# Performance work log

Hardware: AMD Instinct MI355X
Metric: run time of the kernel (lower is better)

## Reference

```python
"""One inference step of a 1-layer hybrid streaming encoder (chunk-causal, CHUNK=64).

Layer: adaLN-conditioned pre-RMSNorm -> ONE combined input projection whose columns are
partitioned into [Conformer-conv GLU pair | attention q | k | v | conv-branch gate | attn-branch gate]
-> two parallel mixers on the same normalised input:
  A) Conformer convolution module (GLU -> causal depthwise conv width 31 -> LayerNorm over
     channels -> swish -> pointwise projection to D_MODEL)
  B) chunk-band attention (each frame reads its own chunk and the previous 8 chunks) with
     per-head QK RMS-norm and a learned per-head bias indexed by clipped relative distance,
     projected to D_MODEL
-> per-channel sigmoid-gated merge -> ONE output projection -> adaLN-gated residual;
then adaLN-conditioned pre-RMSNorm -> SwiGLU FFN -> adaLN-gated residual.

Inputs:
  x_prompt (BATCH, SEQ, D_MODEL), x_sample (DEC_BATCH, DEC_SEQ, D_MODEL)
  c_prompt (BATCH, D_MODEL), c_sample (DEC_BATCH, D_MODEL)
  cache_conv (DEPTH, DEC_BATCH, CONV_K-1, CONV_DIM)   last 30 depthwise-conv input rows
  cache_k, cache_v (DEPTH, DEC_BATCH, L, N_HEADS, HEAD_DIM), L = min(8*CHUNK, PAST_LEN),
     K rows stored after QK-norm; cached rows are positions PAST_LEN-L .. PAST_LEN-1
  weights with a leading DEPTH axis.
Outputs (tuple):
  y_prompt (BATCH, SEQ, D_MODEL)
  y_sample (DEC_BATCH, DEC_SEQ, D_MODEL)
  conv_state_prompt (DEPTH, BATCH, CONV_K-1, CONV_DIM)     last 30 conv-input rows of the prompt
  k_state_prompt, v_state_prompt (DEPTH, BATCH, min(8*CHUNK, SEQ), N_HEADS, HEAD_DIM)
  conv_state_sample (DEPTH, DEC_BATCH, CONV_K-1, CONV_DIM)  updated rolling conv buffer
  k_new_sample, v_new_sample (DEPTH, DEC_BATCH, DEC_SEQ, N_HEADS, HEAD_DIM)  new K/V rows
"""
import math
import jax, jax.numpy as jnp
from jax import lax
import numpy as np

D_MODEL = 1024
BATCH = 2
SEQ = 16384
DEPTH = 1
DEC_BATCH = 32
DEC_SEQ = 64
PAST_LEN = 2048

CHUNK = 64
N_PREV_CHUNKS = 8
BAND_PAST = N_PREV_CHUNKS * CHUNK
BAND_LEN = BAND_PAST + CHUNK
N_HEADS = 8
HEAD_DIM = 64
ATTN_DIM = N_HEADS * HEAD_DIM
CONV_DIM = D_MODEL // 2
CONV_K = 31
MAX_REL = 128
FFN_DIM = ((8 * D_MODEL + 3 * 256 - 1) // (3 * 256)) * 256
N_IN = 2 * CONV_DIM + 3 * ATTN_DIM + 2 * D_MODEL
ATTN_SCALE = 1.0 / math.sqrt(HEAD_DIM)
NORM_EPS = 1e-6
NEG_INF = -1e30


def rms_norm(x, g):
    xf = x.astype(jnp.float32)
    y = xf * lax.rsqrt(jnp.mean(xf * xf, axis=-1, keepdims=True) + NORM_EPS)
    return (y * g.astype(jnp.float32)).astype(x.dtype)


def layer_norm(x, g, b):
    xf = x.astype(jnp.float32)
    mu = jnp.mean(xf, axis=-1, keepdims=True)
    var = jnp.mean(jnp.square(xf - mu), axis=-1, keepdims=True)
    y = (xf - mu) * lax.rsqrt(var + NORM_EPS)
    return (y * g.astype(jnp.float32) + b.astype(jnp.float32)).astype(x.dtype)


def conv_module(u, hist, w_dw, b_dw, ln_g, ln_b, w_out):
    """u: (B,T,CONV_DIM) GLU output; hist: (B,CONV_K-1,CONV_DIM) previous conv-input rows."""
    ext = jnp.concatenate([hist, u], axis=1)
    y = lax.conv_general_dilated(
        ext, w_dw[:, None, :], window_strides=(1,), padding='VALID',
        dimension_numbers=('NWC', 'WIO', 'NWC'), feature_group_count=CONV_DIM)
    y = jax.nn.silu(layer_norm(y + b_dw, ln_g, ln_b))
    return y @ w_out, ext[:, -(CONV_K - 1):]


def band_attend(q, k, v, q_pos, k_pos, rel_bias):
    """q: (B,Tq,H,Dh), k/v: (B,Tk,H,Dh); q_pos (Tq,), k_pos (Tk,) absolute positions."""
    s = jnp.einsum('bqhd,bkhd->bhqk', q, k).astype(jnp.float32) * ATTN_SCALE
    rel = jnp.clip(q_pos[:, None] - k_pos[None, :], -MAX_REL, MAX_REL) + MAX_REL
    s = s + rel_bias[:, rel].astype(jnp.float32)[None]
    qc = (q_pos // CHUNK)[:, None]
    kc = (k_pos // CHUNK)[None, :]
    mask = (k_pos[None, :] >= 0) & (kc <= qc) & (kc >= qc - N_PREV_CHUNKS)
    s = jnp.where(mask[None, None], s, NEG_INF)
    p = jax.nn.softmax(s, axis=-1).astype(v.dtype)
    return jnp.einsum('bhqk,bkhd->bqhd', p, v)


def prompt_band_attention(q, k, v, rel_bias):
    """Per-chunk attention of a full sequence (positions 0..T-1) against its 9-chunk key band."""
    B, T, H, Dh = q.shape
    nc = T // CHUNK
    pad = ((0, 0), (BAND_PAST, 0), (0, 0), (0, 0))
    kp = jnp.pad(k, pad)
    vp = jnp.pad(v, pad)
    qc = q.reshape(B, nc, CHUNK, H, Dh).swapaxes(0, 1)

    def one_chunk(args):
        qn, n = args
        start = n * CHUNK
        kb = lax.dynamic_slice_in_dim(kp, start, BAND_LEN, axis=1)
        vb = lax.dynamic_slice_in_dim(vp, start, BAND_LEN, axis=1)
        q_pos = start + jnp.arange(CHUNK, dtype=jnp.int32)
        k_pos = start - BAND_PAST + jnp.arange(BAND_LEN, dtype=jnp.int32)
        return band_attend(qn, kb, vb, q_pos, k_pos, rel_bias)

    o = lax.map(one_chunk, (qc, jnp.arange(nc, dtype=jnp.int32)))
    return o.swapaxes(0, 1).reshape(B, T, H, Dh)


def encoder_layer(x, c, conv_hist, attend, p):
    B, T, _ = x.shape
    mod = jax.nn.silu(c) @ p['w_ada'] + p['b_ada']
    sh1, sc1, gt1, sh2, sc2, gt2 = [m[:, None, :] for m in jnp.split(mod, 6, axis=-1)]

    h = rms_norm(x, p['norm1_g']) * (1 + sc1) + sh1
    z = h @ p['w_in']
    offs = np.cumsum([CONV_DIM, CONV_DIM, ATTN_DIM, ATTN_DIM, ATTN_DIM, D_MODEL])
    glu_a, glu_b, q, k, v, g_conv, g_attn = jnp.split(z, offs, axis=-1)

    u = glu_a * jax.nn.sigmoid(glu_b)
    conv_out, conv_state = conv_module(u, conv_hist, p['w_dw'], p['b_dw'],
                                       p['conv_ln_g'], p['conv_ln_b'], p['w_conv_out'])

    q = rms_norm(q.reshape(B, T, N_HEADS, HEAD_DIM), p['q_norm_g'])
    k = rms_norm(k.reshape(B, T, N_HEADS, HEAD_DIM), p['k_norm_g'])
    v = v.reshape(B, T, N_HEADS, HEAD_DIM)
    o = attend(q, k, v, p['rel_bias']).reshape(B, T, ATTN_DIM)
    attn_out = o @ p['w_attn_out']

    merged = jax.nn.sigmoid(g_conv) * conv_out + jax.nn.sigmoid(g_attn) * attn_out
    x = x + gt1 * (merged @ p['w_o'])

    h2 = rms_norm(x, p['norm2_g']) * (1 + sc2) + sh2
    gate, up = jnp.split(h2 @ p['w_ffn_in'], 2, axis=-1)
    x = x + gt2 * ((jax.nn.silu(gate) * up) @ p['w_ffn_out'])
    return x, conv_state, k, v


def setup_inputs(seed: int = 0) -> dict:
    key = jax.random.key(seed)
    ks = iter(jax.random.split(key, 32))
    f32 = jnp.float32
    cache_len = min(BAND_PAST, PAST_LEN)

    def nrm(shape, scale):
        return jax.random.normal(next(ks), shape, f32) * scale

    return {
        "x_prompt": nrm((BATCH, SEQ, D_MODEL), 1.0),
        "x_sample": nrm((DEC_BATCH, DEC_SEQ, D_MODEL), 1.0),
        "c_prompt": nrm((BATCH, D_MODEL), 1.0),
        "c_sample": nrm((DEC_BATCH, D_MODEL), 1.0),
        "cache_conv": nrm((DEPTH, DEC_BATCH, CONV_K - 1, CONV_DIM), 1.0),
        "cache_k": nrm((DEPTH, DEC_BATCH, cache_len, N_HEADS, HEAD_DIM), 1.0),
        "cache_v": nrm((DEPTH, DEC_BATCH, cache_len, N_HEADS, HEAD_DIM), 1.0),
        "norm1_g": 1.0 + nrm((DEPTH, D_MODEL), 0.02),
        "norm2_g": 1.0 + nrm((DEPTH, D_MODEL), 0.02),
        "w_ada": nrm((DEPTH, D_MODEL, 6 * D_MODEL), 0.5 * D_MODEL ** -0.5),
        "b_ada": nrm((DEPTH, 6 * D_MODEL), 0.02),
        "w_in": nrm((DEPTH, D_MODEL, N_IN), D_MODEL ** -0.5),
        "w_dw": nrm((DEPTH, CONV_K, CONV_DIM), CONV_K ** -0.5),
        "b_dw": nrm((DEPTH, CONV_DIM), 0.02),
        "conv_ln_g": 1.0 + nrm((DEPTH, CONV_DIM), 0.02),
        "conv_ln_b": nrm((DEPTH, CONV_DIM), 0.02),
        "w_conv_out": nrm((DEPTH, CONV_DIM, D_MODEL), CONV_DIM ** -0.5),
        "q_norm_g": 1.0 + nrm((DEPTH, HEAD_DIM), 0.02),
        "k_norm_g": 1.0 + nrm((DEPTH, HEAD_DIM), 0.02),
        "rel_bias": nrm((DEPTH, N_HEADS, 2 * MAX_REL + 1), 0.5),
        "w_attn_out": nrm((DEPTH, ATTN_DIM, D_MODEL), ATTN_DIM ** -0.5),
        "w_o": nrm((DEPTH, D_MODEL, D_MODEL), D_MODEL ** -0.5),
        "w_ffn_in": nrm((DEPTH, D_MODEL, 2 * FFN_DIM), D_MODEL ** -0.5),
        "w_ffn_out": nrm((DEPTH, FFN_DIM, D_MODEL), FFN_DIM ** -0.5),
    }


def reference(x_prompt, x_sample, c_prompt, c_sample, cache_conv, cache_k, cache_v,
              norm1_g, norm2_g, w_ada, b_ada, w_in, w_dw, b_dw, conv_ln_g, conv_ln_b,
              w_conv_out, q_norm_g, k_norm_g, rel_bias, w_attn_out, w_o, w_ffn_in, w_ffn_out):
    t_new = x_sample.shape[1]
    prompt_state_len = min(BAND_PAST, x_prompt.shape[1])
    xp, xs = x_prompt, x_sample
    conv_p_l, kp_l, vp_l, conv_s_l, ks_l, vs_l = [], [], [], [], [], []

    for l in range(DEPTH):
        p = {
            'norm1_g': norm1_g[l], 'norm2_g': norm2_g[l], 'w_ada': w_ada[l], 'b_ada': b_ada[l],
            'w_in': w_in[l], 'w_dw': w_dw[l], 'b_dw': b_dw[l], 'conv_ln_g': conv_ln_g[l],
            'conv_ln_b': conv_ln_b[l], 'w_conv_out': w_conv_out[l], 'q_norm_g': q_norm_g[l],
            'k_norm_g': k_norm_g[l], 'rel_bias': rel_bias[l], 'w_attn_out': w_attn_out[l],
            'w_o': w_o[l], 'w_ffn_in': w_ffn_in[l], 'w_ffn_out': w_ffn_out[l],
        }

        hist0 = jnp.zeros((xp.shape[0], CONV_K - 1, CONV_DIM), xp.dtype)
        xp, conv_p, k_p, v_p = encoder_layer(xp, c_prompt, hist0, prompt_band_attention, p)
        conv_p_l.append(conv_p)
        kp_l.append(k_p[:, -prompt_state_len:])
        vp_l.append(v_p[:, -prompt_state_len:])

        ck, cv = cache_k[l], cache_v[l]
        cache_len = ck.shape[1]

        def sample_attend(q, k, v, rb, ck=ck, cv=cv, cache_len=cache_len):
            k_all = jnp.concatenate([ck, k], axis=1)
            v_all = jnp.concatenate([cv, v], axis=1)
            q_pos = PAST_LEN + jnp.arange(t_new, dtype=jnp.int32)
            k_pos = jnp.concatenate(
                [PAST_LEN - cache_len + jnp.arange(cache_len, dtype=jnp.int32), q_pos])
            return band_attend(q, k_all, v_all, q_pos, k_pos, rb)

        xs, conv_s, k_s, v_s = encoder_layer(xs, c_sample, cache_conv[l], sample_attend, p)
        conv_s_l.append(conv_s)
        ks_l.append(k_s)
        vs_l.append(v_s)

    conv_state_prompt = jnp.stack(conv_p_l)
    k_state_prompt = jnp.stack(kp_l)
    v_state_prompt = jnp.stack(vp_l)
    conv_state_sample = jnp.stack(conv_s_l)
    k_new_sample = jnp.stack(ks_l)
    v_new_sample = jnp.stack(vs_l)
    return (xp, xs, conv_state_prompt, k_state_prompt, v_state_prompt,
            conv_state_sample, k_new_sample, v_new_sample)
```

## Files before the change

### kernel.hip

```cpp
#include <hip/hip_runtime.h>
#include <hip/hip_cooperative_groups.h>
#include <cstdio>
#include <cstdint>
namespace cg = cooperative_groups;
namespace pg8 {
#define PG8_LAS __attribute__((address_space(3)))
typedef unsigned short bf16_t;
typedef short bf16x8 __attribute__((ext_vector_type(8)));
typedef float f32x4 __attribute__((ext_vector_type(4)));
typedef unsigned u32x4 __attribute__((ext_vector_type(4)));
constexpr int BM = 256, BK = 64, HALF = 128, HTB = HALF * BK * 2  , STAGE_BYTES = 8 * HTB, NXCD = 8, WGM = 8;

__host__ __device__ __forceinline__ int lds_byte(int r, int c) { const int st = (r >> 4) * 2 + (c >> 5), rr = r & 15, cc = c & 31, ob = rr * 64 + cc * 2; return st * 1024 + (ob ^ (((ob >> 9) & 1) << 5)); }
__host__ __device__ __forceinline__ void stage_rc(int b, int& R, int& C) { const int st = b / 1024, sb = b % 1024, swz = sb ^ (((sb >> 9) & 1) << 5); R = (st >> 1) * 16 + swz / 64; C = (st & 1) * 32 + (swz % 64) / 2; }
__host__ __device__ __forceinline__ int perm32(int rho) { const int n = rho >> 4, i = rho & 15; return 8 * (i >> 2) + 4 * n + (i & 3); }

struct Unit { int pm, pn, sub; };
struct Gemm { const bf16_t* A; const bf16_t* Bt; int M, N, K; };

struct StaticOrder {
    int nM, nN, nwg, G, c;
    __host__ __device__ void init(int M, int N, int G_, int c_) { nM = M / BM; nN = N / BM; nwg = nM * nN; G = G_; c = c_; }
    __host__ __device__ void map(int L, Unit& u) const {
        int wgid = L; { const int q = nwg / NXCD, r = nwg % NXCD, xcd = wgid % NXCD, off = wgid / NXCD; wgid = (xcd < r ? xcd * (q + 1) : r * (q + 1) + (xcd - r) * q) + off; }
        const int nig = WGM * nN, gid = wgid / nig, fm = gid * WGM, gsz = (nM - fm) < WGM ? (nM - fm) : WGM;
        u.pm = fm + ((wgid % nig) % gsz); u.pn = (wgid % nig) / gsz; u.sub = -1;
    }
    __host__ __device__ bool next(int i, Unit& u) const { const long L = (long)i * G + c; if (L >= nwg) return false; map((int)L, u); return true; }
    __device__ __forceinline__ void a_ready(const Unit&) const {}
    __device__ __forceinline__ void done(const Unit&) const {}
};

struct TailOrder {
    StaticOrder so; int nfull;
    __host__ __device__ void init(int M, int N, int G_, int c_) { so.init(M, N, G_, c_); nfull = (so.nwg / G_) * G_; }
    __host__ __device__ bool next(int i, Unit& u) const {
        const long L = (long)i * so.G + so.c;
        if (L < nfull) { so.map((int)L, u); return true; }
        const long Lq = L - nfull; if (Lq >= 4L * (so.nwg - nfull)) return false;
        so.map(nfull + (int)(Lq >> 2), u); u.sub = (int)(Lq & 3); return true;
    }
    __device__ __forceinline__ void a_ready(const Unit&) const {}
    __device__ __forceinline__ void done(const Unit&) const {}
};

__device__ __forceinline__ unsigned cvt_pk_bf16(float lo, float hi) { unsigned r; asm volatile("v_cvt_pk_bf16_f32 %0, %1, %2" : "=v"(r) : "v"(lo), "v"(hi)); return r; }
typedef float f32x2 __attribute__((ext_vector_type(2)));
template <class Epi, class Sched, bool ALIGN_EPI = false, bool SP2 = false>
__device__ __forceinline__ void gemm_phase(PG8_LAS unsigned char* lds, const Gemm g, const Sched& S, const Epi& E) {
    const int tid = threadIdx.x, wid = __builtin_amdgcn_readfirstlane(tid >> 6), lane = tid & 63, wr = wid >> 2, wc = wid & 3, fr = lane & 15, fq = lane >> 4;
    const int K = g.K, nt = K / BK;
    unsigned voffA[2], voffB[2];
#pragma unroll
    for (int i = 0; i < 2; ++i) { int R, C; stage_rc(tid * 16 + i * 8192, R, C); const int Rb = Epi::PERM ? ((R & ~31) + perm32(R & 31)) : R;
        voffA[i] = (unsigned)(R * K + C) * 2u; voffB[i] = (unsigned)(Rb * K + C) * 2u; }
    const size_t kstep = (size_t)(BK * 2);
    const size_t hstep = (size_t)HALF * K * 2;
    const size_t tstep = 2 * hstep;
    const unsigned ldsw = (unsigned)wid * 1024u;
    const int aoff = lds_byte(wr * 64 + fr, fq * 8), boff = lds_byte(wc * 32 + fr, fq * 8);
#define PG8_SA(b, h) (((b) * 2 + (h)) * HTB)
#define PG8_SB(b, h) ((4 + (b) * 2 + (h)) * HTB)
#define PG8_STAGE(bufoff, gbase, voff) do { _Pragma("unroll") for (int _i = 0; _i < 2; ++_i) \
        __builtin_amdgcn_global_load_lds((const unsigned*)((const char*)(gbase) + (voff)[_i]), (PG8_LAS unsigned*)(lds + (bufoff) + ldsw + _i * 8192), 16, 0, 0); } while (0)
#define PG8_LDA(dst, b, h) do { _Pragma("unroll") for (int m = 0; m < 4; ++m) _Pragma("unroll") for (int k = 0; k < 2; ++k) dst[m][k] = *(const PG8_LAS bf16x8*)(lds + PG8_SA(b, h) + aoff + m * 2048 + k * 1024); } while (0)
#define PG8_LDB(dst, b, h) do { _Pragma("unroll") for (int n = 0; n < 2; ++n) _Pragma("unroll") for (int k = 0; k < 2; ++k) dst[n][k] = *(const PG8_LAS bf16x8*)(lds + PG8_SB(b, h) + boff + n * 2048 + k * 1024); } while (0)
#define PG8_MMA(ai, bj, At, Bt) do { __builtin_amdgcn_s_setprio(1); _Pragma("unroll") for (int m = 0; m < 4; ++m) _Pragma("unroll") for (int n = 0; n < 2; ++n) _Pragma("unroll") for (int k = 0; k < 2; ++k) \
        acc[ai][bj][m][n] = __builtin_amdgcn_mfma_f32_16x16x32_bf16(Bt[n][k], At[m][k], acc[ai][bj][m][n], 0, 0, 0); __builtin_amdgcn_s_setprio(0); } while (0)
#define PG8_WAIT_V(n) asm volatile("s_waitcnt vmcnt(" #n ")" ::: "memory")
#define PG8_WAIT_L(n) asm volatile("s_waitcnt lgkmcnt(" #n ")" ::: "memory")
#define PG8_BAR __builtin_amdgcn_s_barrier()
#define PG8_SCHED __builtin_amdgcn_sched_barrier(0)
    Unit cur, nxt; int ui = 0;
    if (!S.next(0, cur)) return;
    f32x4 acc[2][2][4][2];
#pragma unroll
    for (int a = 0; a < 2; ++a)
#pragma unroll
        for (int b = 0; b < 2; ++b)
#pragma unroll
            for (int m = 0; m < 4; ++m)
#pragma unroll
                for (int n = 0; n < 2; ++n) acc[a][b][m][n] = (f32x4){0.f, 0.f, 0.f, 0.f};
    bf16x8 At[4][2], B0[2][2], B1[2][2];
#define PG8_AOFF(u) ((u).sub >= 2 ? hstep : (size_t)0)
#define PG8_BOFF(u) (((u).sub >= 0 && ((u).sub & 1)) ? hstep : (size_t)0)
    const char* cA = (const char*)g.A + (size_t)cur.pm * tstep + PG8_AOFF(cur); const char* cB = (const char*)g.Bt + (size_t)cur.pn * tstep + PG8_BOFF(cur);
    S.a_ready(cur);
    if constexpr (SP2) {
        PG8_STAGE(PG8_SB(0, 0), cB, voffB); PG8_STAGE(PG8_SB(0, 1), cB + hstep, voffB); PG8_STAGE(PG8_SA(0, 0), cA, voffA); PG8_STAGE(PG8_SA(0, 1), cA + hstep, voffA);
        if (wr == 1) PG8_BAR;
        PG8_WAIT_V(2); PG8_BAR;
        PG8_STAGE(PG8_SB(1, 0), cB + kstep, voffB); PG8_STAGE(PG8_SA(1, 0), cA + kstep, voffA); PG8_STAGE(PG8_SB(1, 1), cB + hstep + kstep, voffB);
        PG8_WAIT_V(6); PG8_BAR;
    } else {
        PG8_STAGE(PG8_SB(0, 0), cB, voffB); PG8_STAGE(PG8_SA(0, 0), cA, voffA); PG8_STAGE(PG8_SB(0, 1), cB + hstep, voffB); PG8_STAGE(PG8_SA(0, 1), cA + hstep, voffA);
        if (wr == 1) PG8_BAR;
        PG8_WAIT_V(4); PG8_BAR;
        PG8_STAGE(PG8_SB(1, 0), cB + kstep, voffB); PG8_STAGE(PG8_SA(1, 0), cA + kstep, voffA); PG8_STAGE(PG8_SB(1, 1), cB + hstep + kstep, voffB);
        PG8_WAIT_V(6); PG8_BAR;
    }
    for (;;) {
        const bool has_next = S.next(ui + 1, nxt);
        const char* nA = has_next ? (const char*)g.A + (size_t)nxt.pm * tstep + PG8_AOFF(nxt) : cA; const char* nB = has_next ? (const char*)g.Bt + (size_t)nxt.pn * tstep + PG8_BOFF(nxt) : cB;
        const bool full = cur.sub < 0;
        for (int t = 0; t < nt; t += 2) {
            const bool last = (t == nt - 2);
            const char* a1 = cA + (size_t)(t + 1) * kstep;
            const char* a2 = last ? nA : cA + (size_t)(t + 2) * kstep; const char* b2 = last ? nB : cB + (size_t)(t + 2) * kstep;
            const char* a3 = a2 + kstep; const char* b3 = b2 + kstep;
            if (last && has_next) S.a_ready(nxt);
            if constexpr (SP2) {
            PG8_LDB(B0, 0, 0); PG8_LDB(B1, 0, 1); PG8_SCHED; PG8_LDA(At, 0, 0); PG8_STAGE(PG8_SA(1, 1), a1 + hstep, voffA);
            PG8_WAIT_V(8); PG8_WAIT_L(0); PG8_BAR; PG8_MMA(0, 0, At, B0); if (full) PG8_MMA(0, 1, At, B1); PG8_BAR; PG8_SCHED;
            PG8_LDA(At, 0, 1); PG8_STAGE(PG8_SB(0, 0), b2, voffB); PG8_STAGE(PG8_SB(0, 1), b2 + hstep, voffB); PG8_STAGE(PG8_SA(0, 0), a2, voffA);
            PG8_WAIT_V(8); PG8_WAIT_L(0); PG8_BAR; if (full) { PG8_MMA(1, 0, At, B0); PG8_MMA(1, 1, At, B1); } PG8_BAR; PG8_SCHED;
            PG8_LDB(B0, 1, 0); PG8_LDB(B1, 1, 1); PG8_SCHED; PG8_LDA(At, 1, 0); PG8_STAGE(PG8_SA(0, 1), a2 + hstep, voffA);
            PG8_WAIT_V(8); PG8_WAIT_L(0); PG8_BAR; PG8_MMA(0, 0, At, B0); if (full) PG8_MMA(0, 1, At, B1); PG8_BAR; PG8_SCHED;
            PG8_LDA(At, 1, 1); PG8_STAGE(PG8_SB(1, 0), b3, voffB); PG8_STAGE(PG8_SB(1, 1), b3 + hstep, voffB); PG8_STAGE(PG8_SA(1, 0), a3, voffA);
            PG8_WAIT_V(8); PG8_WAIT_L(0); PG8_BAR; if (full) { PG8_MMA(1, 0, At, B0); PG8_MMA(1, 1, At, B1); } PG8_BAR; PG8_SCHED;
            } else {
            PG8_LDB(B0, 0, 0); PG8_SCHED; PG8_LDA(At, 0, 0); PG8_STAGE(PG8_SA(1, 1), a1 + hstep, voffA);
            PG8_WAIT_L(8); PG8_BAR; PG8_WAIT_L(0); PG8_MMA(0, 0, At, B0); PG8_BAR; PG8_SCHED;
            PG8_LDB(B1, 0, 1); PG8_STAGE(PG8_SB(0, 0), b2, voffB);
            PG8_BAR; PG8_WAIT_L(0); PG8_MMA(0, 1, At, B1); PG8_BAR;
            PG8_LDA(At, 0, 1); PG8_STAGE(PG8_SA(0, 0), a2, voffA);
            PG8_BAR; PG8_WAIT_L(0); PG8_MMA(1, 0, At, B0); PG8_BAR; PG8_SCHED;
            PG8_STAGE(PG8_SB(0, 1), b2 + hstep, voffB);
            PG8_WAIT_V(6); PG8_BAR; PG8_MMA(1, 1, At, B1); PG8_BAR;
            PG8_LDB(B0, 1, 0); PG8_SCHED; PG8_LDA(At, 1, 0); PG8_STAGE(PG8_SA(0, 1), a2 + hstep, voffA);
            PG8_WAIT_L(8); PG8_BAR; PG8_WAIT_L(0); PG8_MMA(0, 0, At, B0); PG8_BAR; PG8_SCHED;
            PG8_LDB(B1, 1, 1); PG8_STAGE(PG8_SB(1, 0), b3, voffB);
            PG8_BAR; PG8_WAIT_L(0); PG8_MMA(0, 1, At, B1); PG8_BAR;
            PG8_LDA(At, 1, 1); PG8_STAGE(PG8_SA(1, 0), a3, voffA);
            PG8_BAR; PG8_WAIT_L(0); PG8_MMA(1, 0, At, B0); PG8_BAR; PG8_SCHED;
            PG8_STAGE(PG8_SB(1, 1), b3 + hstep, voffB);
            PG8_WAIT_V(6); PG8_BAR; PG8_MMA(1, 1, At, B1); PG8_BAR;
            }
        }
        if constexpr (ALIGN_EPI) { if (wr == 0) PG8_BAR; }
        if constexpr (!Epi::AFTER_DRAIN) { E(acc, cur, wr, wc, fr, fq); S.done(cur); }
        if (!has_next) break;
        if (!E.keep_acc(cur)) {
#pragma unroll
        for (int a = 0; a < 2; ++a)
#pragma unroll
            for (int b = 0; b < 2; ++b)
#pragma unroll
                for (int m = 0; m < 4; ++m)
#pragma unroll
                    for (int n = 0; n < 2; ++n) acc[a][b][m][n] = (f32x4){0.f, 0.f, 0.f, 0.f};
        }
        cur = nxt; cA = nA; cB = nB; ++ui;
        if constexpr (ALIGN_EPI) { if (wr == 1) PG8_BAR; }
    }
    PG8_WAIT_V(0);
    if constexpr (!ALIGN_EPI) { if (wr == 0) PG8_BAR; }
    PG8_BAR;
    if constexpr (Epi::AFTER_DRAIN) { E.fused(acc, cur, wr, wc, fr, fq, lds, wid, lane); S.done(cur); }
#undef PG8_AOFF
#undef PG8_BOFF
#undef PG8_SA
#undef PG8_SB
#undef PG8_STAGE
#undef PG8_LDA
#undef PG8_LDB
#undef PG8_MMA
#undef PG8_WAIT_V
#undef PG8_WAIT_L
#undef PG8_BAR
#undef PG8_SCHED
}
}

#define LAS __attribute__((address_space(3)))
typedef unsigned short bf16_t;
typedef float f32x4 __attribute__((ext_vector_type(4)));
typedef float f32x2 __attribute__((ext_vector_type(2)));
typedef float f32x16 __attribute__((ext_vector_type(16)));
typedef short bf16x8 __attribute__((ext_vector_type(8)));
typedef short s16x4 __attribute__((ext_vector_type(4)));
typedef unsigned u32x4 __attribute__((ext_vector_type(4)));
typedef unsigned u32x2 __attribute__((ext_vector_type(2)));

constexpr int DM = 1024, TP = 16384, NBP = 2, NBS = 32, TS = 64;
constexpr int NTP = NBP * TP, NTS = NBS * TS, NTOK = NTP + NTS;
constexpr int NB = NBP + NBS;
constexpr int AD = 512, CD = 512, NHEAD = 8, HD = 64, FF = 2816, NIN = 4608, CK = 31, BANDP = 512, SKV = 576;
constexpr int NROWT = NTOK / 256;
constexpr float EPS = 1e-6f, LOG2E = 1.4426950408889634f, QSCALE = 0.125f * 1.4426950408889634f;
constexpr int NWAVES = 8, NTHREADS = 512;

constexpr size_t MiB = 1u << 20;
constexpr size_t WS_BAR = 1 * MiB + 896 * 1024  , WS_MOD = 0, WS_CVEC = 1 * MiB, WS_WC = 2 * MiB, WS_WA = 3 * MiB, WS_WO = 4 * MiB, WS_WF1 = 6 * MiB, WS_WF2 = 17 * MiB;
constexpr size_t WS_WIN = 24 * MiB, WS_H = 32 * MiB, WS_WV = 100 * MiB, WS_U = 101 * MiB, WS_Q = 135 * MiB, WS_K = 169 * MiB, WS_VT = 219 * MiB, WS_SG = 269 * MiB, WS_SS = 405 * MiB;
constexpr size_t WS_Y = 32 * MiB, WS_O = 66 * MiB, WS_M1 = 101 * MiB, WS_MG = 169 * MiB, WS_A2 = 269 * MiB, WS_X1 = 337 * MiB, WS_ACT = 32 * MiB, WS_END = 410 * MiB;
static_assert(WS_H - WS_WIN == (size_t)4096 * 1024 * 2 && WS_WV - WS_H == (size_t)NTOK * 1024 * 2, "concatenated [Win | H | Wv] tile space");
constexpr size_t OUT_Y = 0, OUT_CSP = 35651584, OUT_KSP = 35682304, OUT_VSP = 36206592, OUT_CSS = 36730880, OUT_KNS = 37222400, OUT_VNS = 38270976, OUT_END = 39319552;
constexpr int LDS_BYTES = 147456;

__device__ __forceinline__ unsigned pk2(float lo, float hi) { typedef __bf16 b2 __attribute__((ext_vector_type(2))); f32x2 v = {lo, hi}; b2 b = __builtin_convertvector(v, b2); return __builtin_bit_cast(unsigned, b); }
__device__ __forceinline__ float bf_lo(unsigned w) { return __uint_as_float(w << 16); }
__device__ __forceinline__ float bf_hi(unsigned w) { return __uint_as_float(w & 0xffff0000u); }
__device__ __forceinline__ float sigm(float x) { return __builtin_amdgcn_rcpf(1.f + __builtin_amdgcn_exp2f(-LOG2E * x)); }
__device__ __forceinline__ u32x4 pack8(f32x4 a, f32x4 b) { u32x4 w; w.x = pk2(a[0], a[1]); w.y = pk2(a[2], a[3]); w.z = pk2(b[0], b[1]); w.w = pk2(b[2], b[3]); return w; }
__device__ __forceinline__ int bid_of(int row) { return row < NTP ? (row >> 14) : NBP + ((row - NTP) >> 6); }
__device__ __forceinline__ float wave_sum(float v) {
#pragma unroll
    for (int o = 1; o < 64; o <<= 1) v += __shfl_xor(v, o);
    return v;
}
__device__ __forceinline__ float quad_sum(float v) { v += __shfl_xor(v, 16); v += __shfl_xor(v, 32); return v; }

typedef const f32x4 (&AccRef)[2][2][4][2];

struct EpiIn {
    static constexpr bool PERM = true, AFTER_DRAIN = false;
    __device__ __forceinline__ bool keep_acc(const pg8::Unit&) const { return false; }
    bf16_t *U, *Q, *K, *VT, *SG; float* out; const float *qg, *kg;
    __device__ __forceinline__ void operator()(AccRef acc, const pg8::Unit& u, int wr, int wc, int fr, int fq) const {
        if (u.pm >= 16 + NROWT) {
            const int dg0 = (u.pm - 16 - NROWT) * 256 + wr * 64 + fr, tk0 = (u.pn - 16) * 256 + wc * 32 + fq * 8;
#pragma unroll
            for (int ai = 0; ai < 2; ++ai)
#pragma unroll
                for (int m = 0; m < 4; ++m) { const int dg = dg0 + ai * 128 + m * 16;
#pragma unroll
                    for (int bj = 0; bj < 2; ++bj) { const int tok = tk0 + bj * 128; const f32x4 v0 = acc[ai][bj][m][0], v1 = acc[ai][bj][m][1]; const u32x4 w = pack8(v0, v1);
                        int kidx; float* o;
                        if (tok < NTP) { const int b = tok >> 14, t = tok & (TP - 1); kidx = tok; o = (t >= TP - BANDP) ? out + OUT_VSP + ((size_t)(b * BANDP + t - (TP - BANDP)) * AD + dg) : nullptr; }
                        else { const int ts = tok - NTP; kidx = NTP + (ts >> 6) * SKV + BANDP + (ts & 63); o = out + OUT_VNS + ((size_t)ts * AD + dg); }
                        { const int kv0 = kidx & 63; bf16_t* vp = VT + ((size_t)((kidx >> 6) * NHEAD + (dg >> 6)) * 8 + ((dg >> 5) & 1) * 4 + (kv0 >> 4)) * 512 + (dg & 31) * 8 + ((kv0 >> 3) & 1) * 4;
                          *(u32x2*)vp = (u32x2){w.x, w.y}; *(u32x2*)(vp + 256) = (u32x2){w.z, w.w}; }
                        if (o) {
#pragma unroll
                            for (int j = 0; j < 4; ++j) { o[(size_t)j * AD] = v0[j]; o[(size_t)(j + 4) * AD] = v1[j]; } }
                    } }
            return;
        }
        const int row0 = (u.pm - 16) * 256 + wr * 64 + fr, pn = u.pn, cw = wc * 32 + fq * 8;
        if (pn < 4) {
#pragma unroll
            for (int ai = 0; ai < 2; ++ai)
#pragma unroll
                for (int m = 0; m < 4; ++m) { const int row = row0 + ai * 128 + m * 16; f32x4 r0, r1;
#pragma unroll
                    for (int e = 0; e < 4; ++e) { r0[e] = acc[ai][0][m][0][e] * sigm(acc[ai][1][m][0][e]); r1[e] = acc[ai][0][m][1][e] * sigm(acc[ai][1][m][1][e]); }
                    *(u32x4*)(U + (size_t)row * CD + pn * 128 + cw) = pack8(r0, r1); }
        } else if (pn < 8) {
// ... 129 lines not shown
#pragma unroll
                for (int bj = 0; bj < 2; ++bj)
#pragma unroll
                    for (int n = 0; n < 2; ++n) { const int col = col0 + bj * 128 + n * 4; const float* mb = mod + (size_t)b1 * 6144; gt[bj][n] = *(const f32x4*)(mb + 2048 + col); gs[bj][n] = *(const f32x4*)(g2 + col) * (*(const f32x4*)(mb + 4096 + col) + 1.f); } }
#pragma unroll
            for (int mp = 0; mp < 2; ++mp) {
                f32x4 xv[2][2][2];
#pragma unroll
                for (int mm = 0; mm < 2; ++mm) { const int row = rowa + (2 * mp + mm) * 16 + fr; const float* xr = row < NTP ? xp + (size_t)row * DM : xs + (size_t)(row - NTP) * DM;
#pragma unroll
                    for (int bj = 0; bj < 2; ++bj) { if (qt && bj) break;
#pragma unroll
                        for (int n = 0; n < 2; ++n) xv[mm][bj][n] = *(const f32x4*)(xr + col0 + bj * 128 + n * 4); } }
#pragma unroll
                for (int mm = 0; mm < 2; ++mm) { const int m = 2 * mp + mm, row = rowa + m * 16 + fr;
#pragma unroll
                    for (int bj = 0; bj < 2; ++bj) { if (qt && bj) break; f32x4 x1[2]; float ss = 0.f;
#pragma unroll
                        for (int n = 0; n < 2; ++n) { x1[n] = xv[mm][bj][n] + gt[bj][n] * acc[ai][bj][m][n];
                            ss += (x1[n][0] * x1[n][0] + x1[n][1] * x1[n][1]) + (x1[n][2] * x1[n][2] + x1[n][3] * x1[n][3]); }
                        *(u32x4*)(X1 + (size_t)row * DM + col0 + bj * 128) = pack8(x1[0], x1[1]);
                        *(u32x4*)(A2 + (size_t)row * DM + col0 + bj * 128) = pack8(x1[0] * gs[bj][0], x1[1] * gs[bj][1]);
                        ss = quad_sum(ss); if (fq == 0) SS[(size_t)row * 32 + u.pn * 8 + (cq + bj) * 4 + wc] = ss; } } } }
    }
};
struct EpiFfn {
    static constexpr bool PERM = true, AFTER_DRAIN = false;
    __device__ __forceinline__ bool keep_acc(const pg8::Unit&) const { return false; }
    const float *SS, *cvec; bf16_t* ACT;
    __device__ __forceinline__ void operator()(AccRef acc, const pg8::Unit& u, int wr, int wc, int fr, int fq) const {
        const int cl = u.pn * 128 + wc * 32 + fq * 8, rowa0 = u.pm * 256 + wr * 64, b0 = bid_of(rowa0), b1 = bid_of(rowa0 + 128);
        f32x4 pt[2][4], pu[2][4];
#pragma unroll
        for (int ai = 0; ai < 2; ++ai)
#pragma unroll
            for (int m = 0; m < 4; ++m) { const float* sp = SS + (size_t)(rowa0 + ai * 128 + m * 16 + fr) * 32 + fq * 8; pt[ai][m] = *(const f32x4*)sp; pu[ai][m] = *(const f32x4*)(sp + 4); }
        const float* cb = cvec + (size_t)b0 * (2 * FF) + cl;
        f32x4 cg0 = *(const f32x4*)(cb), cg1 = *(const f32x4*)(cb + 4), cu0 = *(const f32x4*)(cb + FF), cu1 = *(const f32x4*)(cb + FF + 4);
#pragma unroll
        for (int ai = 0; ai < 2; ++ai) {
            if (ai == 1 && b1 != b0) { const float* c1 = cvec + (size_t)b1 * (2 * FF) + cl; cg0 = *(const f32x4*)(c1); cg1 = *(const f32x4*)(c1 + 4); cu0 = *(const f32x4*)(c1 + FF); cu1 = *(const f32x4*)(c1 + FF + 4); }
#pragma unroll
            for (int m = 0; m < 4; ++m) { const int row = rowa0 + ai * 128 + m * 16 + fr; const f32x4 a4 = pt[ai][m], b4 = pu[ai][m];
                const float rstd = rsqrtf(quad_sum(((a4[0] + a4[1]) + (a4[2] + a4[3])) + ((b4[0] + b4[1]) + (b4[2] + b4[3]))) * (1.f / DM) + EPS);
                const f32x4 g0 = acc[ai][0][m][0] * rstd + cg0, g1 = acc[ai][0][m][1] * rstd + cg1, u0 = acc[ai][1][m][0] * rstd + cu0, u1 = acc[ai][1][m][1] * rstd + cu1; f32x4 r0, r1;
#pragma unroll
                for (int e = 0; e < 4; ++e) { r0[e] = g0[e] * sigm(g0[e]) * u0[e]; r1[e] = g1[e] * sigm(g1[e]) * u1[e]; }
                *(u32x4*)(ACT + (size_t)row * FF + cl) = pack8(r0, r1); } }
    }
};
struct EpiOut {
    static constexpr bool PERM = true, AFTER_DRAIN = false;
    __device__ __forceinline__ bool keep_acc(const pg8::Unit&) const { return false; }
    const float* mod; const bf16_t* X1; float* Y;
    __device__ __forceinline__ void operator()(AccRef acc, const pg8::Unit& u, int wr, int wc, int fr, int fq) const {
        const bool qt = u.sub >= 0; const int roff = u.sub >= 2 ? 128 : 0, coff = (qt && (u.sub & 1)) ? 128 : 0;
        const int col0 = u.pn * 256 + coff + wc * 32 + fq * 8, rowa0 = u.pm * 256 + roff + wr * 64, b0 = bid_of(rowa0), b1 = bid_of(rowa0 + 128);
        u32x4 xw[2][4][2];
#pragma unroll
        for (int ai = 0; ai < 2; ++ai) { if (qt && ai) break;
#pragma unroll
            for (int m = 0; m < 4; ++m)
#pragma unroll
                for (int bj = 0; bj < 2; ++bj) { if (qt && bj) break; xw[ai][m][bj] = *(const u32x4*)(X1 + (size_t)(rowa0 + ai * 128 + m * 16 + fr) * DM + col0 + bj * 128); } }
        f32x4 gt[2][2];
#pragma unroll
        for (int bj = 0; bj < 2; ++bj) { if (qt && bj) break; const float* mb = mod + (size_t)b0 * 6144 + 5120 + col0 + bj * 128; gt[bj][0] = *(const f32x4*)mb; gt[bj][1] = *(const f32x4*)(mb + 4); }
#pragma unroll
        for (int ai = 0; ai < 2; ++ai) { if (qt && ai) break;
            if (ai == 1 && b1 != b0) {
#pragma unroll
                for (int bj = 0; bj < 2; ++bj) { const float* mb = mod + (size_t)b1 * 6144 + 5120 + col0 + bj * 128; gt[bj][0] = *(const f32x4*)mb; gt[bj][1] = *(const f32x4*)(mb + 4); } }
#pragma unroll
            for (int m = 0; m < 4; ++m) { const size_t ro = (size_t)(rowa0 + ai * 128 + m * 16 + fr) * DM;
#pragma unroll
                for (int bj = 0; bj < 2; ++bj) { if (qt && bj) break; const int col = col0 + bj * 128; const u32x4 w = xw[ai][m][bj];
                    *(f32x4*)(Y + ro + col) = (f32x4){bf_lo(w.x), bf_hi(w.x), bf_lo(w.y), bf_hi(w.y)} + gt[bj][0] * acc[ai][bj][m][0];
                    *(f32x4*)(Y + ro + col + 4) = (f32x4){bf_lo(w.z), bf_hi(w.z), bf_lo(w.w), bf_hi(w.w)} + gt[bj][1] * acc[ai][bj][m][1]; } } }
    }
};

__device__ __forceinline__ void tr_item(const float* W, int N, int k0, int n0, bf16_t* WT, size_t ldo, int drowA, int drowB, LAS float* scr, int lane) {
    f32x4 v[16];
    const float* wp = W + (size_t)(k0 + (lane >> 4)) * N + n0 + (lane & 15) * 4;
#pragma unroll
    for (int i = 0; i < 16; ++i) v[i] = *(const f32x4*)(wp + (size_t)(4 * i) * N);
#pragma unroll
    for (int i = 0; i < 16; ++i) { LAS float* d = scr + (4 * i + (lane >> 4)) * 65 + (lane & 15) * 4; d[0] = v[i][0]; d[1] = v[i][1]; d[2] = v[i][2]; d[3] = v[i][3]; }
    asm volatile("s_waitcnt lgkmcnt(0)" ::: "memory");
    const int c = lane & 7;
#pragma unroll
    for (int j = 0; j < 8; ++j) { const int n = (lane >> 3) + 8 * j; const LAS float* sp = scr + (8 * c) * 65 + n;
        u32x4 o; o.x = pk2(sp[0 * 65], sp[1 * 65]); o.y = pk2(sp[2 * 65], sp[3 * 65]); o.z = pk2(sp[4 * 65], sp[5 * 65]); o.w = pk2(sp[6 * 65], sp[7 * 65]);
        const int drow = (j < 4 ? drowA + n : drowB + n - 32);
        *(u32x4*)(WT + (size_t)drow * ldo + k0 + 8 * c) = o; }
    asm volatile("s_waitcnt lgkmcnt(0)" ::: "memory");
}
__device__ __forceinline__ int win_dest(int n0) {
    if (n0 < 512) return 256 * (n0 >> 7) + (n0 & 127);
    if (n0 < 1024) { const int n = n0 - 512; return 256 * (n >> 7) + 128 + (n & 127); }
    if (n0 < 2048) { const int base = n0 < 1536 ? 1024 : 1536, n = n0 - base; return base + 256 * (n >> 8) + 128 * ((n & 63) >> 5) + 32 * ((n & 255) >> 6); }
    if (n0 < 2560) return -(n0 - 2048) - 1;
    if (n0 < 3584) { const int n = n0 - 2560; return 2048 + 256 * (n >> 7) + (n & 127); }
    { const int n = n0 - 3584; return 2048 + 256 * (n >> 7) + 128 + (n & 127); }
}
__device__ __forceinline__ int ffn_dest(int n0) { if (n0 < FF) return 256 * (n0 >> 7) + (n0 & 127); const int n = n0 - FF; return 256 * (n >> 7) + 128 + (n & 127); }

template <int MODE> __device__ __forceinline__ void gemv34(LAS unsigned char* lds, int task, const float* W, int N, const float* bias, float* out, const float* cp, const float* cs, const float* mod, int tid, int lane, int wave) {
    LAS float* S = (LAS float*)lds;
    { f32x2 sv[NB];
#pragma unroll
      for (int b = 0; b < NB; ++b) sv[b] = MODE == 0 ? *(const f32x2*)((b < NBP ? cp + b * DM : cs + (b - NBP) * DM) + 2 * tid) : *(const f32x2*)(mod + (size_t)b * 6144 + 3072 + 2 * tid);
#pragma unroll
      for (int b = 0; b < NB; ++b) { f32x2 v = sv[b]; if (MODE == 0) { v[0] *= sigm(v[0]); v[1] *= sigm(v[1]); } *(LAS f32x2*)(S + b * DM + 2 * tid) = v; } }
    __syncthreads();
    float acc[NB];
#pragma unroll
    for (int b = 0; b < NB; ++b) acc[b] = 0.f;
    const int kbase = wave * 128 + (lane >> 5) * 64;
    const float* wp = W + (size_t)kbase * N + task * 32 + (lane & 31);
    const LAS float* sp = S + kbase;
#pragma unroll 2
    for (int k4 = 0; k4 < 16; ++k4) { const float w0 = wp[0], w1 = wp[N], w2 = wp[2 * (size_t)N], w3 = wp[3 * (size_t)N]; wp += 4 * (size_t)N;
#pragma unroll
        for (int b = 0; b < NB; ++b) { const f32x4 s4 = *(const LAS f32x4*)(sp + b * DM + 4 * k4); acc[b] += (s4[0] * w0 + s4[1] * w1) + (s4[2] * w2 + s4[3] * w3); } }
    __syncthreads();
#pragma unroll
    for (int b = 0; b < NB; ++b) S[(wave * NB + b) * 64 + lane] = acc[b];
    __syncthreads();
// ... 272 lines not shown
                    *(u32x2*)(H + (size_t)(4 * g4 + r) * DM + 4 * lane + 256 * j) = (u32x2){pk2(hh[0], hh[1]), pk2(hh[2], hh[3])}; } }
#pragma unroll
            for (int r = 0; r < 4; ++r)
#pragma unroll
                for (int j = 0; j < 4; ++j) v[r][j] = vn[r][j];
#pragma unroll
            for (int j = 0; j < 4; ++j) { gm[j] = gmn[j]; sh[j] = shn[j]; }
            g4 = gn; } }
#undef P1_LOAD
        REPSYNC(1);
    }
    SEAM(1);
    if (IN(2)) for (int rep = 0; rep < REPS(2); ++rep) {
        pg8::Gemm g{WIN, WIN, NTOK, 4096, DM}; OrderIn S; S.init(G, bx);
        EpiIn E{U, Q, KB, VT, SG, out, a.in[I_QG], a.in[I_KG]};
        pg8::gemm_phase<EpiIn, OrderIn, true, true>(lds, g, S, E);
        REPSYNC(2);
    }
    SEAM(2);
    if (IN(3)) {
        const bool cbal = (G == 256); const int cfirst = !cbal ? bx : (vcu < 64 ? 960 + vcu : vcu - 64), cstep = !cbal ? G : (vcu < 64 ? 64 : 192), cend = (cbal && vcu >= 64) ? 960 : 1024 + 64;
        for (int rep = 0; rep < REPS(3); ++rep)
        for (int cu = cfirst; cu < cend; cu += cstep) conv_unit(cu, lds, U, a.in[I_CCONV], a.in[I_WDW], a.in[I_BDW], a.in[I_LNG], a.in[I_LNB], Y, out, tid, lane, wave);
        LAS float* rb = (LAS float*)lds;
        for (int idx = tid; idx < NHEAD * 257; idx += NTHREADS) rb[idx] = (a.in[I_RB][idx] - a.in[I_RB][(idx / 257) * 257 + 256]) * LOG2E;
        __syncthreads();
        for (int rep = 0; rep < REPS(8); ++rep)
        for (int wu = gw; wu < 8192 + 512; wu += NGW) attn_unit(wu, Q, KB, VT, O, rb, lane);
        __syncthreads();
    }
    SEAM(3);
    if (IN(4)) for (int rep = 0; rep < REPS(4); ++rep) {
        static_assert(WS_O - WS_Y == (size_t)NROWT * 256 * CD * 2 && WS_WA - WS_WC == (size_t)4 * 256 * CD * 2, "concatenated [Y | O] and [Wc | Wa] tile spaces");
        PairOrder S; S.init(NTOK, DM, G, bx); pg8::Gemm g{Y, WC, NTOK, DM, CD}; EpiMergeFused E{SG, MG};
        pg8::gemm_phase<EpiMergeFused, PairOrder, true, true>(lds, g, S, E);
        REPSYNC(4);
    }
    SEAM(4);
    if (IN(5)) for (int rep = 0; rep < REPS(5); ++rep) {
        pg8::TailOrder S; S.init(NTOK, DM, G, bx); pg8::Gemm g{MG, WO, NTOK, DM, DM};
        EpiX1 E{a.in[I_XP], a.in[I_XS], MOD, a.in[I_N2G], (bf16_t*)(ws + WS_X1), A2, SS};
        pg8::gemm_phase<EpiX1, pg8::TailOrder, true, true>(lds, g, S, E);
        REPSYNC(5);
    }
    SEAM(5);
    if (IN(6)) for (int rep = 0; rep < REPS(6); ++rep) {
        pg8::StaticOrder S; S.init(NTOK, 2 * FF, G, bx); pg8::Gemm g{A2, WF1, NTOK, 2 * FF, DM};
        EpiFfn E{SS, CVEC, ACT};
        pg8::gemm_phase<EpiFfn, pg8::StaticOrder, true, true>(lds, g, S, E);
        REPSYNC(6);
    }
    SEAM(6);
    if (IN(7)) {
        pg8::TailOrder S; S.init(NTOK, DM, G, bx); pg8::Gemm g{ACT, WF2, NTOK, DM, FF};
        EpiOut E{MOD, (const bf16_t*)(ws + WS_X1), out + OUT_Y};
        pg8::gemm_phase<EpiOut, pg8::TailOrder, true, true>(lds, g, S, E);
    }
#undef IN
#undef SEAM
}

#ifndef MK_SPLIT
#define MK_SPLIT 0
#endif
extern "C" void kernel_launch(void* const* d_in, const int* in_sizes, int n_in, void* d_out, int out_size, void* d_ws, size_t ws_size, hipStream_t stream) {
    static int grid = 0;
    if (grid == 0) {
        if (n_in != 24 || out_size != (int)OUT_END || ws_size < WS_END) { fprintf(stderr, "kernel_launch: unexpected problem (n_in %d, out %d, ws %zu)\n", n_in, out_size, ws_size); grid = -1; return; }
        int dev = 0, cus = 0, per_cu = 0;
        hipGetDevice(&dev); hipDeviceGetAttribute(&cus, hipDeviceAttributeMultiprocessorCount, dev);
        hipFuncSetAttribute((const void*)fwd_mega, hipFuncAttributeMaxDynamicSharedMemorySize, LDS_BYTES);
        hipOccupancyMaxActiveBlocksPerMultiprocessor(&per_cu, (const void*)fwd_mega, NTHREADS, LDS_BYTES);
        if (per_cu < 1) { fprintf(stderr, "kernel_launch: occupancy query says %d blocks per CU\n", per_cu); grid = -1; return; }
        grid = cus * 1;
    }
    if (grid < 0) return;
    Args a{};
    for (int i = 0; i < 24; ++i) a.in[i] = (const float*)d_in[i];
    a.out = (float*)d_out; a.ws = (unsigned char*)d_ws;
#if MK_SPLIT
    for (int p = 0; p < NPHASE; ++p) { a.ph_lo = p; a.ph_hi = p + 1; void* args[] = {&a};
        hipError_t e = hipLaunchCooperativeKernel((const void*)fwd_mega, dim3(grid), dim3(NTHREADS), args, LDS_BYTES, stream);
        if (e != hipSuccess) { fprintf(stderr, "launch %d failed: %s\n", p, hipGetErrorString(e)); break; } }
#else
    if (hipMemsetAsync((char*)d_ws + WS_BAR, 0, 16384, stream) != hipSuccess) { fprintf(stderr, "kernel_launch: memset of the barrier words failed\n"); return; }
    a.ph_lo = 0; a.ph_hi = NPHASE; void* args[] = {&a};
    hipError_t e = hipLaunchCooperativeKernel((const void*)fwd_mega, dim3(grid), dim3(NTHREADS), args, LDS_BYTES, stream);
    if (e != hipSuccess) fprintf(stderr, "cooperative launch failed: %s (grid %d)\n", hipGetErrorString(e), grid);
#endif
}
```

Baseline: 1.370 ms.

## Split-K the tail tiles of the final FFN down-projection with partial-sum reduction

The leftover tiles of the last GEMM (the part that does not fill a whole wave of workgroups) were previously split into four quarter tiles. They are now split four ways along K. Each workgroup writes a full 256x256 fp32 partial, the first partial also adds the residual, and after a barrier a grid-wide pass sums the four partials into the output. This aims to give the tail wave full-size MFMA tiles with better operand reuse. In exchange it adds extra workspace traffic and a barrier.

```diff
diff --git a/kernel.hip b/kernel.hip
--- a/kernel.hip
+++ b/kernel.hip
@@ -39,6 +39,20 @@
         if (L < nfull) { so.map((int)L, u); return true; }
         const long Lq = L - nfull; if (Lq >= 4L * (so.nwg - nfull)) return false;
         so.map(nfull + (int)(Lq >> 2), u); u.sub = (int)(Lq & 3); return true;
+    }
+    __device__ __forceinline__ void a_ready(const Unit&) const {}
+    __device__ __forceinline__ void done(const Unit&) const {}
+};
+
+__host__ __device__ __forceinline__ int kpart0(int nt, int p) { return ((nt * p) / 4 + 1) & ~1; }
+struct KSplitOrder {
+    StaticOrder so; int nfull;
+    __host__ __device__ void init(int M, int N, int G_, int c_) { so.init(M, N, G_, c_); nfull = (so.nwg / G_) * G_; }
+    __host__ __device__ bool next(int i, Unit& u) const {
+        const long L = (long)i * so.G + so.c;
+        if (L < nfull) { so.map((int)L, u); return true; }
+        const long Lq = L - nfull; if (Lq >= 4L * (so.nwg - nfull)) return false;
+        so.map(nfull + (int)(Lq >> 2), u); u.sub = 8 + (int)Lq; return true;
     }
     __device__ __forceinline__ void a_ready(const Unit&) const {}
     __device__ __forceinline__ void done(const Unit&) const {}
@@ -83,8 +97,8 @@
 #pragma unroll
                 for (int n = 0; n < 2; ++n) acc[a][b][m][n] = (f32x4){0.f, 0.f, 0.f, 0.f};
     bf16x8 At[4][2], B0[2][2], B1[2][2];
-#define PG8_AOFF(u) ((u).sub >= 2 ? hstep : (size_t)0)
-#define PG8_BOFF(u) (((u).sub >= 0 && ((u).sub & 1)) ? hstep : (size_t)0)
+#define PG8_AOFF(u) ((((u).sub & ~1) == 2 ? hstep : (size_t)0) + ((u).sub >= 8 ? (size_t)kpart0(nt, ((u).sub - 8) & 3) * kstep : (size_t)0))
+#define PG8_BOFF(u) ((((u).sub == 1 || (u).sub == 3) ? hstep : (size_t)0) + ((u).sub >= 8 ? (size_t)kpart0(nt, ((u).sub - 8) & 3) * kstep : (size_t)0))
     const char* cA = (const char*)g.A + (size_t)cur.pm * tstep + PG8_AOFF(cur); const char* cB = (const char*)g.Bt + (size_t)cur.pn * tstep + PG8_BOFF(cur);
     S.a_ready(cur);
     if constexpr (SP2) {
@@ -103,9 +117,10 @@
     for (;;) {
         const bool has_next = S.next(ui + 1, nxt);
         const char* nA = has_next ? (const char*)g.A + (size_t)nxt.pm * tstep + PG8_AOFF(nxt) : cA; const char* nB = has_next ? (const char*)g.Bt + (size_t)nxt.pn * tstep + PG8_BOFF(nxt) : cB;
-        const bool full = cur.sub < 0;
-        for (int t = 0; t < nt; t += 2) {
-            const bool last = (t == nt - 2);
+        const bool full = cur.sub < 0 || cur.sub >= 8;
+        const int ntu = cur.sub >= 8 ? kpart0(nt, ((cur.sub - 8) & 3) + 1) - kpart0(nt, (cur.sub - 8) & 3) : nt;
+        for (int t = 0; t < ntu; t += 2) {
+            const bool last = (t == ntu - 2);
             const char* a1 = cA + (size_t)(t + 1) * kstep;
             const char* a2 = last ? nA : cA + (size_t)(t + 2) * kstep; const char* b2 = last ? nB : cB + (size_t)(t + 2) * kstep;
             const char* a3 = a2 + kstep; const char* b3 = b2 + kstep;
@@ -194,7 +209,7 @@
 constexpr size_t MiB = 1u << 20;
 constexpr size_t WS_BAR = 1 * MiB + 896 * 1024  , WS_MOD = 0, WS_CVEC = 1 * MiB, WS_WC = 2 * MiB, WS_WA = 3 * MiB, WS_WO = 4 * MiB, WS_WF1 = 6 * MiB, WS_WF2 = 17 * MiB;
 constexpr size_t WS_WIN = 24 * MiB, WS_H = 32 * MiB, WS_WV = 100 * MiB, WS_U = 101 * MiB, WS_Q = 135 * MiB, WS_K = 169 * MiB, WS_VT = 219 * MiB, WS_SG = 269 * MiB, WS_SS = 405 * MiB;
-constexpr size_t WS_Y = 32 * MiB, WS_O = 66 * MiB, WS_M1 = 101 * MiB, WS_MG = 169 * MiB, WS_A2 = 269 * MiB, WS_X1 = 337 * MiB, WS_ACT = 32 * MiB, WS_END = 410 * MiB;
+constexpr size_t WS_Y = 32 * MiB, WS_O = 66 * MiB, WS_M1 = 101 * MiB, WS_MG = 169 * MiB, WS_A2 = 269 * MiB, WS_X1 = 337 * MiB, WS_ACT = 32 * MiB, WS_PART = 410 * MiB  , WS_END = 442 * MiB;
 static_assert(WS_H - WS_WIN == (size_t)4096 * 1024 * 2 && WS_WV - WS_H == (size_t)NTOK * 1024 * 2, "concatenated [Win | H | Wv] tile space");
 constexpr size_t OUT_Y = 0, OUT_CSP = 35651584, OUT_KSP = 35682304, OUT_VSP = 36206592, OUT_CSS = 36730880, OUT_KNS = 37222400, OUT_VNS = 38270976, OUT_END = 39319552;
 constexpr int LDS_BYTES = 147456;
@@ -430,29 +445,39 @@
 struct EpiOut {
     static constexpr bool PERM = true, AFTER_DRAIN = false;
     __device__ __forceinline__ bool keep_acc(const pg8::Unit&) const { return false; }
-    const float* mod; const bf16_t* X1; float* Y;
+    const float* mod; const bf16_t* X1; float* Y; float* PART;
     __device__ __forceinline__ void operator()(AccRef acc, const pg8::Unit& u, int wr, int wc, int fr, int fq) const {
-        const bool qt = u.sub >= 0; const int roff = u.sub >= 2 ? 128 : 0, coff = (qt && (u.sub & 1)) ? 128 : 0;
-        const int col0 = u.pn * 256 + coff + wc * 32 + fq * 8, rowa0 = u.pm * 256 + roff + wr * 64, b0 = bid_of(rowa0), b1 = bid_of(rowa0 + 128);
-        u32x4 xw[2][4][2];
-#pragma unroll
-        for (int ai = 0; ai < 2; ++ai) { if (qt && ai) break;
+        asm volatile("" : "+v"(fr), "+v"(fq));
+        const int col0 = u.pn * 256 + wc * 32 + fq * 8, rowa0 = u.pm * 256 + wr * 64, b0 = bid_of(rowa0), b1 = bid_of(rowa0 + 128);
+        if (u.sub >= 8) {
+            const int sp = u.sub - 8; const bool p0 = (sp & 3) == 0; float* pp = PART + (size_t)sp * 65536 + (size_t)(wr * 64 + fr) * 256 + wc * 32 + fq * 8;
+#pragma unroll
+            for (int ai = 0; ai < 2; ++ai) { const float* mb = mod + (size_t)(ai ? b1 : b0) * 6144 + 5120 + col0;
+#pragma unroll
+                for (int bj = 0; bj < 2; ++bj) { const f32x4 g0 = *(const f32x4*)(mb + bj * 128), g1 = *(const f32x4*)(mb + bj * 128 + 4);
+                    u32x4 xw[4];
+                    if (p0) {
+#pragma unroll
+                        for (int m = 0; m < 4; ++m) xw[m] = *(const u32x4*)(X1 + (size_t)(rowa0 + ai * 128 + m * 16 + fr) * DM + col0 + bj * 128); }
+#pragma unroll
+                    for (int m = 0; m < 4; ++m) { f32x4 v0 = g0 * acc[ai][bj][m][0], v1 = g1 * acc[ai][bj][m][1];
+                        if (p0) { const u32x4 w = xw[m]; v0 += (f32x4){bf_lo(w.x), bf_hi(w.x), bf_lo(w.y), bf_hi(w.y)}; v1 += (f32x4){bf_lo(w.z), bf_hi(w.z), bf_lo(w.w), bf_hi(w.w)}; }
+                        float* q = pp + (size_t)(ai * 128 + m * 16) * 256 + bj * 128; *(f32x4*)q = v0; *(f32x4*)(q + 4) = v1; } } }
+            return;
+        }
+#pragma unroll
+        for (int ai = 0; ai < 2; ++ai) { const float* mb = mod + (size_t)(ai ? b1 : b0) * 6144 + 5120 + col0;
+            u32x4 xw[4][2]; f32x4 gt[2][2];
 #pragma unroll
             for (int m = 0; m < 4; ++m)
 #pragma unroll
-                for (int bj = 0; bj < 2; ++bj) { if (qt && bj) break; xw[ai][m][bj] = *(const u32x4*)(X1 + (size_t)(rowa0 + ai * 128 + m * 16 + fr) * DM + col0 + bj * 128); } }
-        f32x4 gt[2][2];
-#pragma unroll
-        for (int bj = 0; bj < 2; ++bj) { if (qt && bj) break; const float* mb = mod + (size_t)b0 * 6144 + 5120 + col0 + bj * 128; gt[bj][0] = *(const f32x4*)mb; gt[bj][1] = *(const f32x4*)(mb + 4); }
-#pragma unroll
-        for (int ai = 0; ai < 2; ++ai) { if (qt && ai) break;
-            if (ai == 1 && b1 != b0) {
-#pragma unroll
-                for (int bj = 0; bj < 2; ++bj) { const float* mb = mod + (size_t)b1 * 6144 + 5120 + col0 + bj * 128; gt[bj][0] = *(const f32x4*)mb; gt[bj][1] = *(const f32x4*)(mb + 4); } }
+                for (int bj = 0; bj < 2; ++bj) xw[m][bj] = *(const u32x4*)(X1 + (size_t)(rowa0 + ai * 128 + m * 16 + fr) * DM + col0 + bj * 128);
+#pragma unroll
+            for (int bj = 0; bj < 2; ++bj) { gt[bj][0] = *(const f32x4*)(mb + bj * 128); gt[bj][1] = *(const f32x4*)(mb + bj * 128 + 4); }
 #pragma unroll
             for (int m = 0; m < 4; ++m) { const size_t ro = (size_t)(rowa0 + ai * 128 + m * 16 + fr) * DM;
 #pragma unroll
-                for (int bj = 0; bj < 2; ++bj) { if (qt && bj) break; const int col = col0 + bj * 128; const u32x4 w = xw[ai][m][bj];
+                for (int bj = 0; bj < 2; ++bj) { const int col = col0 + bj * 128; const u32x4 w = xw[m][bj];
                     *(f32x4*)(Y + ro + col) = (f32x4){bf_lo(w.x), bf_hi(w.x), bf_lo(w.y), bf_hi(w.y)} + gt[bj][0] * acc[ai][bj][m][0];
                     *(f32x4*)(Y + ro + col + 4) = (f32x4){bf_lo(w.z), bf_hi(w.z), bf_lo(w.w), bf_hi(w.w)} + gt[bj][1] * acc[ai][bj][m][1]; } } }
     }
@@ -831,9 +856,15 @@
     }
     SEAM(6);
     if (IN(7)) {
-        pg8::TailOrder S; S.init(NTOK, DM, G, bx); pg8::Gemm g{ACT, WF2, NTOK, DM, FF};
-        EpiOut E{MOD, (const bf16_t*)(ws + WS_X1), out + OUT_Y};
-        pg8::gemm_phase<EpiOut, pg8::TailOrder, true, true>(lds, g, S, E);
+        pg8::KSplitOrder S; S.init(NTOK, DM, G, bx); pg8::Gemm g{ACT, WF2, NTOK, DM, FF};
+        EpiOut E{MOD, (const bf16_t*)(ws + WS_X1), out + OUT_Y, (float*)(ws + WS_PART)};
+        pg8::gemm_phase<EpiOut, pg8::KSplitOrder, true, true>(lds, g, S, E);
+        { const int nleft = S.so.nwg - S.nfull;
+          if (nleft > 0) { xcd_barrier(xbar); const float* PT = (const float*)(ws + WS_PART);
+            for (int it = bx * NTHREADS + tid; it < nleft * 16384; it += G * NTHREADS) { const int slot = it >> 14, e4 = it & 16383, r = e4 >> 6, c4 = (e4 & 63) * 4; pg8::Unit zu; S.so.map(S.nfull + slot, zu);
+                const float* q = PT + (size_t)slot * 4 * 65536 + (size_t)r * 256 + c4;
+                const f32x4 v = (*(const f32x4*)q + *(const f32x4*)(q + 65536)) + (*(const f32x4*)(q + 2 * 65536) + *(const f32x4*)(q + 3 * 65536));
+                *(f32x4*)(out + OUT_Y + (size_t)(zu.pm * 256 + r) * DM + zu.pn * 256 + c4) = v; } } }
     }
 #undef IN
 #undef SEAM
```

Result: no change. 1.353 ms (-1.2%).
